# Performance work log

Hardware: AMD Instinct MI355X
Metric: run time of the kernel (lower is better)

The kernel has to match this reference:

```python
import jax, jax.numpy as jnp
from jax import lax

D_MODEL = 1024
BATCH = 8
SEQ = 8192
DEPTH = 1

CTX_LEN = 256
GRID_W = 64
LRU_WIDTH = 512
LRU_HEADS = 8
LRU_HEAD_DIM = LRU_WIDTH // LRU_HEADS
LRU_CONV_W = 4
LRU_CONV_LEFT = 2
LRU_C = 8.0
MLA_HEADS = 8
QK_NOPE_DIM = 64
QK_ROPE_DIM = 32
QK_HEAD_DIM = QK_NOPE_DIM + QK_ROPE_DIM
V_HEAD_DIM = 64
Q_LORA_RANK = 256
KV_LORA_RANK = 128
MLA_WIDTH = MLA_HEADS * V_HEAD_DIM
MLA_SCALE = QK_HEAD_DIM ** -0.5
ROPE_PAIRS_PER_AXIS = QK_ROPE_DIM // 4
ROPE_BASE = 10000.0
Q_BLOCK = 128
MIX_WIDTH = LRU_WIDTH + MLA_WIDTH
OFF_GATE = LRU_WIDTH
OFF_CQ = 2 * LRU_WIDTH
OFF_CKV = OFF_CQ + Q_LORA_RANK
OFF_KR = OFF_CKV + KV_LORA_RANK
IN_PROJ_WIDTH = OFF_KR + QK_ROPE_DIM
D_FF = 2816
FFN_CONV_W = 3
FFN_CONV_LEFT = 1
N_MOD = 6
NORM_EPS = 1e-6


def rms_norm(x, g):
    xf = x.astype(jnp.float32)
    y = xf * lax.rsqrt(jnp.mean(xf * xf, axis=-1, keepdims=True) + NORM_EPS)
    return (y * g.astype(jnp.float32)).astype(x.dtype)


def modulate(h, shift, scale):
    return h * (1 + scale) + shift


def dwconv(x, w, b, left):
    k_width = w.shape[0]
    n = x.shape[1]
    xp = jnp.pad(x, ((0, 0), (left, k_width - 1 - left), (0, 0)))
    out = b
    for k in range(k_width):
        out = out + xp[:, k:k + n] * w[k]
    return out


def axial_rope_tables(n_tokens, dtype):
    rows = n_tokens // GRID_W
    row = jnp.repeat(jnp.arange(rows, dtype=jnp.float32), GRID_W)
    col = jnp.tile(jnp.arange(GRID_W, dtype=jnp.float32), rows)
    inv_freq = ROPE_BASE ** (-jnp.arange(ROPE_PAIRS_PER_AXIS, dtype=jnp.float32) / ROPE_PAIRS_PER_AXIS)
    ang = jnp.concatenate([row[:, None] * inv_freq, col[:, None] * inv_freq], axis=-1)
    return jnp.cos(ang).astype(dtype), jnp.sin(ang).astype(dtype)


def axial_rope(x, cos, sin):
    p = ROPE_PAIRS_PER_AXIS
    xr1, xr2, xc1, xc2 = jnp.split(x, 4, axis=-1)
    cr, cc = cos[..., :p], cos[..., p:]
    sr, sc = sin[..., :p], sin[..., p:]
    return jnp.concatenate([xr1 * cr - xr2 * sr, xr2 * cr + xr1 * sr,
                            xc1 * cc - xc2 * sc, xc2 * cc + xc1 * sc], axis=-1)


def split_in_proj(p):
    return (p[..., :OFF_GATE], p[..., OFF_GATE:OFF_CQ], p[..., OFF_CQ:OFF_CKV],
            p[..., OFF_CKV:OFF_KR], p[..., OFF_KR:IN_PROJ_WIDTH])


def rglru_coeffs(xc, w_a, b_a, w_x, b_x, lam):
    bsz, n, _ = xc.shape
    xh = xc.reshape(bsz, n, LRU_HEADS, LRU_HEAD_DIM)
    r = jax.nn.sigmoid(jnp.einsum('blhi,hij->blhj', xh, w_a).reshape(bsz, n, LRU_WIDTH) + b_a)
    i = jax.nn.sigmoid(jnp.einsum('blhi,hij->blhj', xh, w_x).reshape(bsz, n, LRU_WIDTH) + b_x)
    log_a = -LRU_C * r.astype(jnp.float32) * jax.nn.softplus(-lam.astype(jnp.float32))
    a = jnp.exp(log_a)
    u = jnp.sqrt(-jnp.expm1(2 * log_a)) * (i * xc).astype(jnp.float32)
    return a, u


def linear_scan(a, u, h0, reverse):
    if reverse:
        a, u = jnp.flip(a, 1), jnp.flip(u, 1)
    combine = lambda l, r: (l[0] * r[0], r[0] * l[1] + r[1])
    a_cum, u_cum = lax.associative_scan(combine, (a, u), axis=1)
    h = u_cum if h0 is None else a_cum * h0[:, None, :] + u_cum
    return jnp.flip(h, 1) if reverse else h


def mla_keys_values(ckv, kr, g_kv, w_ukv, cos, sin):
    bsz, n, _ = ckv.shape
    kv = (rms_norm(ckv, g_kv) @ w_ukv).reshape(bsz, n, MLA_HEADS, QK_NOPE_DIM + V_HEAD_DIM)
    k_nope, v = kv[..., :QK_NOPE_DIM], kv[..., QK_NOPE_DIM:]
    if cos is not None:
        kr = axial_rope(kr, cos, sin)
    k_rope = jnp.broadcast_to(kr[:, :, None, :], (bsz, n, MLA_HEADS, QK_ROPE_DIM))
    return jnp.concatenate([k_nope, k_rope], axis=-1), v


def mla_queries(cq, g_q, w_uq, cos, sin):
    bsz, n, _ = cq.shape
    q = (rms_norm(cq, g_q) @ w_uq).reshape(bsz, n, MLA_HEADS, QK_HEAD_DIM)
    q_nope, q_rope = q[..., :QK_NOPE_DIM], q[..., QK_NOPE_DIM:]
    if cos is not None:
        q_rope = axial_rope(q_rope, cos, sin)
    return jnp.concatenate([q_nope, q_rope], axis=-1)


def softmax_attention(q, k, v):
    s = jnp.einsum('bqhd,bkhd->bhqk', q, k).astype(jnp.float32) * MLA_SCALE
    p = jax.nn.softmax(s, axis=-1).astype(v.dtype)
    return jnp.einsum('bhqk,bkhd->bqhd', p, v)


def token_mixers(h_lat, h_ctx, cos, sin, w_in, lru_conv_w, lru_conv_b, lru_w_a, lru_b_a,
                 lru_w_x, lru_b_x, lru_lambda, mla_g_q, mla_w_uq, mla_g_kv, mla_w_ukv, w_out,
                 with_ctx_out):
    bsz, n_lat, _ = h_lat.shape
    n_ctx = h_ctx.shape[1]
    xr_l, gr_l, cq_l, ckv_l, kr_l = split_in_proj(h_lat @ w_in)
    xr_c, gr_c, cq_c, ckv_c, kr_c = split_in_proj(h_ctx @ w_in)

    xcv_l = dwconv(xr_l, lru_conv_w, lru_conv_b, LRU_CONV_LEFT)
    xcv_c = dwconv(xr_c, lru_conv_w, lru_conv_b, LRU_CONV_LEFT)
    lat_states, ctx_states = [], []
    for d, reverse in enumerate((False, True)):
        params_d = (lru_w_a[d], lru_b_a[d], lru_w_x[d], lru_b_x[d], lru_lambda[d])
        a_c, u_c = rglru_coeffs(xcv_c, *params_d)
        h_c = linear_scan(a_c, u_c, None, reverse)
        h0 = h_c[:, 0] if reverse else h_c[:, -1]
        a_l, u_l = rglru_coeffs(xcv_l, *params_d)
        lat_states.append(linear_scan(a_l, u_l, h0, reverse))
        ctx_states.append(h_c)
    y_lru_l = (lat_states[0] + lat_states[1]).astype(h_lat.dtype) * jax.nn.gelu(gr_l)

    k_c, v_c = mla_keys_values(ckv_c, kr_c, mla_g_kv, mla_w_ukv, None, None)
    k_l, v_l = mla_keys_values(ckv_l, kr_l, mla_g_kv, mla_w_ukv, cos, sin)
    q_l = mla_queries(cq_l, mla_g_q, mla_w_uq, cos[:, None], sin[:, None])
    k_all = jnp.concatenate([k_c, k_l], axis=1)
    v_all = jnp.concatenate([v_c, v_l], axis=1)
    n_blocks = n_lat // Q_BLOCK
    q_blocks = q_l.reshape(bsz, n_blocks, Q_BLOCK, MLA_HEADS, QK_HEAD_DIM).swapaxes(0, 1)
    o_blocks = lax.map(lambda qb: softmax_attention(qb, k_all, v_all), q_blocks)
    y_mla_l = o_blocks.swapaxes(0, 1).reshape(bsz, n_lat, MLA_WIDTH)
    y_lat = jnp.concatenate([y_lru_l, y_mla_l], axis=-1) @ w_out
    if not with_ctx_out:
        return y_lat, None

    y_lru_c = (ctx_states[0] + ctx_states[1]).astype(h_ctx.dtype) * jax.nn.gelu(gr_c)
    q_c = mla_queries(cq_c, mla_g_q, mla_w_uq, None, None)
    y_mla_c = softmax_attention(q_c, k_c, v_c).reshape(bsz, n_ctx, MLA_WIDTH)
    y_ctx = jnp.concatenate([y_lru_c, y_mla_c], axis=-1) @ w_out
    return y_lat, y_ctx


def conv_ffn(h, w_up, conv_w, conv_b, w_down):
    up = dwconv(h @ w_up, conv_w, conv_b, FFN_CONV_LEFT)
    u, g = up[..., :D_FF], up[..., D_FF:]
    return (jax.nn.silu(g) * u) @ w_down


def setup_inputs(seed: int = 0) -> dict:
    key = jax.random.key(seed)
    ks = jax.random.split(key, 32)
    L = DEPTH
    f32 = jnp.float32

    def nrm(k, shape, scale):
        return jax.random.normal(k, shape, f32) * scale

    def gain(k, shape):
        return 1.0 + 0.1 * jax.random.normal(k, shape, f32)

    a8 = jax.random.uniform(ks[17], (L, 2, LRU_WIDTH), f32, minval=0.9, maxval=0.999)
    a_base = a8 ** (1.0 / LRU_C)
    lam = jnp.log(a_base) - jnp.log1p(-a_base)
    return {
        "x": nrm(ks[0], (BATCH, SEQ, D_MODEL), 1.0),
        "c": nrm(ks[1], (BATCH, D_MODEL), 1.0),
        "ctx": nrm(ks[2], (BATCH, CTX_LEN, D_MODEL), 1.0),
        "c_ctx": nrm(ks[3], (D_MODEL,), 1.0),
        "w_mod": nrm(ks[4], (L, D_MODEL, N_MOD * D_MODEL), D_MODEL ** -0.5),
        "b_mod": nrm(ks[5], (L, N_MOD * D_MODEL), 0.02),
        "g_pre_mix": gain(ks[6], (L, D_MODEL)),
        "g_post_mix": gain(ks[7], (L, D_MODEL)),
        "g_pre_ffn": gain(ks[8], (L, D_MODEL)),
        "g_post_ffn": gain(ks[9], (L, D_MODEL)),
        "w_in": nrm(ks[10], (L, D_MODEL, IN_PROJ_WIDTH), D_MODEL ** -0.5),
        "lru_conv_w": nrm(ks[11], (L, LRU_CONV_W, LRU_WIDTH), LRU_CONV_W ** -0.5),
        "lru_conv_b": nrm(ks[12], (L, LRU_WIDTH), 0.02),
        "lru_w_a": nrm(ks[13], (L, 2, LRU_HEADS, LRU_HEAD_DIM, LRU_HEAD_DIM), LRU_HEAD_DIM ** -0.5),
        "lru_b_a": nrm(ks[14], (L, 2, LRU_WIDTH), 0.1),
        "lru_w_x": nrm(ks[15], (L, 2, LRU_HEADS, LRU_HEAD_DIM, LRU_HEAD_DIM), LRU_HEAD_DIM ** -0.5),
        "lru_b_x": nrm(ks[16], (L, 2, LRU_WIDTH), 0.1),
        "lru_lambda": lam,
        "mla_g_q": gain(ks[18], (L, Q_LORA_RANK)),
        "mla_w_uq": nrm(ks[19], (L, Q_LORA_RANK, MLA_HEADS * QK_HEAD_DIM), Q_LORA_RANK ** -0.5),
        "mla_g_kv": gain(ks[20], (L, KV_LORA_RANK)),
        "mla_w_ukv": nrm(ks[21], (L, KV_LORA_RANK, MLA_HEADS * (QK_NOPE_DIM + V_HEAD_DIM)), KV_LORA_RANK ** -0.5),
        "w_out": nrm(ks[22], (L, MIX_WIDTH, D_MODEL), MIX_WIDTH ** -0.5),
        "ffn_w_up": nrm(ks[23], (L, D_MODEL, 2 * D_FF), D_MODEL ** -0.5),
        "ffn_conv_w": nrm(ks[24], (L, FFN_CONV_W, 2 * D_FF), FFN_CONV_W ** -0.5),
        "ffn_conv_b": nrm(ks[25], (L, 2 * D_FF), 0.02),
        "ffn_w_down": nrm(ks[26], (L, D_FF, D_MODEL), D_FF ** -0.5),
    }


def reference(x, c, ctx, c_ctx, w_mod, b_mod, g_pre_mix, g_post_mix, g_pre_ffn, g_post_ffn,
              w_in, lru_conv_w, lru_conv_b, lru_w_a, lru_b_a, lru_w_x, lru_b_x, lru_lambda,
              mla_g_q, mla_w_uq, mla_g_kv, mla_w_ukv, w_out, ffn_w_up, ffn_conv_w, ffn_conv_b,
              ffn_w_down):
    n_lat = x.shape[1]
    cos, sin = axial_rope_tables(n_lat, x.dtype)
    xc = ctx
    for l in range(DEPTH):
        last = l == DEPTH - 1
        mod_l = jax.nn.silu(c) @ w_mod[l] + b_mod[l]
        mod_c = jax.nn.silu(c_ctx) @ w_mod[l] + b_mod[l]
        sh1, sc1, gt1, sh2, sc2, gt2 = jnp.split(mod_l[:, None, :], N_MOD, axis=-1)
        csh1, csc1, cgt1, csh2, csc2, cgt2 = jnp.split(mod_c, N_MOD, axis=-1)

        h_l = modulate(rms_norm(x, g_pre_mix[l]), sh1, sc1)
        h_c = modulate(rms_norm(xc, g_pre_mix[l]), csh1, csc1)
        y_l, y_c = token_mixers(h_l, h_c, cos, sin, w_in[l], lru_conv_w[l], lru_conv_b[l],
                                lru_w_a[l], lru_b_a[l], lru_w_x[l], lru_b_x[l], lru_lambda[l],
                                mla_g_q[l], mla_w_uq[l], mla_g_kv[l], mla_w_ukv[l], w_out[l],
                                not last)
        x = x + gt1 * rms_norm(y_l, g_post_mix[l])
        f_l = conv_ffn(modulate(rms_norm(x, g_pre_ffn[l]), sh2, sc2),
                       ffn_w_up[l], ffn_conv_w[l], ffn_conv_b[l], ffn_w_down[l])
        x = x + gt2 * rms_norm(f_l, g_post_ffn[l])

        if not last:
# ... rest of the reference not shown
```

## Files before the change

### kernel.hip

```cpp
#include <hip/hip_runtime.h>
#include <hip/hip_cooperative_groups.h>
#include <cstdio>
#include <cstdint>
namespace cg = cooperative_groups;
#ifndef MK_COOP
#define MK_COOP 1
#endif
namespace pg8 {
#define PG8_LAS __attribute__((address_space(3)))
typedef unsigned short bf16_t;
typedef short bf16x8 __attribute__((ext_vector_type(8)));
typedef float f32x4 __attribute__((ext_vector_type(4)));
typedef unsigned u32x4 __attribute__((ext_vector_type(4)));
constexpr int BM = 256, BK = 64, HALF = 128, HTB = HALF * BK * 2  , STAGE_BYTES = 8 * HTB, NXCD = 8, WGM = 8;

__host__ __device__ __forceinline__ int lds_byte(int r, int c) { const int st = (r >> 4) * 2 + (c >> 5), rr = r & 15, cc = c & 31, ob = rr * 64 + cc * 2; return st * 1024 + (ob ^ (((ob >> 9) & 1) << 5)); }
__host__ __device__ __forceinline__ void stage_rc(int b, int& R, int& C) { const int st = b / 1024, sb = b % 1024, swz = sb ^ (((sb >> 9) & 1) << 5); R = (st >> 1) * 16 + swz / 64; C = (st & 1) * 32 + (swz % 64) / 2; }
__host__ __device__ __forceinline__ int perm32(int rho) { const int n = rho >> 4, i = rho & 15; return 8 * (i >> 2) + 4 * n + (i & 3); }

struct Unit { int pm, pn; };
struct Gemm { const bf16_t* A; const bf16_t* Bt; int M, N, K, lda, ldb; };

struct StaticOrder {
    int nM, nN, nwg, G, c;
// ... 101 lines not shown
        const char* nA = has_next ? (const char*)g.A + (size_t)nxt.pm * tstepA : cA; const char* nB = has_next ? (const char*)g.Bt + (size_t)nxt.pn * tstepB : cB;
        for (int t = 0; t < nt; t += 2) {
            const bool last = (t == nt - 2);
            const char* a1 = cA + (size_t)(t + 1) * kstep;
            const char* a2 = last ? nA : cA + (size_t)(t + 2) * kstep; const char* b2 = last ? nB : cB + (size_t)(t + 2) * kstep;
            const char* a3 = a2 + kstep; const char* b3 = b2 + kstep;
            if (last && has_next) S.a_ready(nxt);
            if constexpr (SP2) {
            PG8_LDB(B0, 0, 0); PG8_LDB(B1, 0, 1); PG8_SCHED; PG8_LDA(At, 0, 0); PG8_STAGE(PG8_SA(1, 1), a1 + hstepA, voffA);
            PG8_WAIT_V(8); PG8_WAIT_L(0); PG8_BAR; PG8_MMA(0, 0, At, B0); PG8_MMA(0, 1, At, B1); PG8_BAR; PG8_SCHED;
            PG8_LDA(At, 0, 1); PG8_STAGE(PG8_SB(0, 0), b2, voffB); PG8_STAGE(PG8_SB(0, 1), b2 + hstepB, voffB); PG8_STAGE(PG8_SA(0, 0), a2, voffA);
            PG8_WAIT_V(8); PG8_WAIT_L(0); PG8_BAR; PG8_MMA(1, 0, At, B0); PG8_MMA(1, 1, At, B1); PG8_BAR; PG8_SCHED;
            PG8_LDB(B0, 1, 0); PG8_LDB(B1, 1, 1); PG8_SCHED; PG8_LDA(At, 1, 0); PG8_STAGE(PG8_SA(0, 1), a2 + hstepA, voffA);
            PG8_WAIT_V(8); PG8_WAIT_L(0); PG8_BAR; PG8_MMA(0, 0, At, B0); PG8_MMA(0, 1, At, B1); PG8_BAR; PG8_SCHED;
            PG8_LDA(At, 1, 1); PG8_STAGE(PG8_SB(1, 0), b3, voffB); PG8_STAGE(PG8_SB(1, 1), b3 + hstepB, voffB); PG8_STAGE(PG8_SA(1, 0), a3, voffA);
            PG8_WAIT_V(8); PG8_WAIT_L(0); PG8_BAR; PG8_MMA(1, 0, At, B0); PG8_MMA(1, 1, At, B1); PG8_BAR; PG8_SCHED;
            } else {
            PG8_LDB(B0, 0, 0); PG8_SCHED; PG8_LDA(At, 0, 0); PG8_STAGE(PG8_SA(1, 1), a1 + hstepA, voffA);
            PG8_WAIT_L(8); PG8_BAR; PG8_WAIT_L(0); PG8_MMA(0, 0, At, B0); PG8_BAR; PG8_SCHED;
            PG8_LDB(B1, 0, 1); PG8_STAGE(PG8_SB(0, 0), b2, voffB);
            PG8_BAR; PG8_WAIT_L(0); PG8_MMA(0, 1, At, B1); PG8_BAR;
            PG8_LDA(At, 0, 1); PG8_STAGE(PG8_SA(0, 0), a2, voffA);
            PG8_BAR; PG8_WAIT_L(0); PG8_MMA(1, 0, At, B0); PG8_BAR; PG8_SCHED;
            PG8_STAGE(PG8_SB(0, 1), b2 + hstepB, voffB);
            PG8_WAIT_V(6); PG8_BAR; PG8_MMA(1, 1, At, B1); PG8_BAR;
            PG8_LDB(B0, 1, 0); PG8_SCHED; PG8_LDA(At, 1, 0); PG8_STAGE(PG8_SA(0, 1), a2 + hstepA, voffA);
            PG8_WAIT_L(8); PG8_BAR; PG8_WAIT_L(0); PG8_MMA(0, 0, At, B0); PG8_BAR; PG8_SCHED;
            PG8_LDB(B1, 1, 1); PG8_STAGE(PG8_SB(1, 0), b3, voffB);
            PG8_BAR; PG8_WAIT_L(0); PG8_MMA(0, 1, At, B1); PG8_BAR;
            PG8_LDA(At, 1, 1); PG8_STAGE(PG8_SA(1, 0), a3, voffA);
            PG8_BAR; PG8_WAIT_L(0); PG8_MMA(1, 0, At, B0); PG8_BAR; PG8_SCHED;
            PG8_STAGE(PG8_SB(1, 1), b3 + hstepB, voffB);
            PG8_WAIT_V(6); PG8_BAR; PG8_MMA(1, 1, At, B1); PG8_BAR;
            }
        }
        if constexpr (ALIGN_EPI) { if (wr == 0) PG8_BAR; }
        if constexpr (!Epi::AFTER_DRAIN) { E(acc, cur, wr, wc, fr, fq); S.done(cur); }
        if (!has_next) break;
#pragma unroll
        for (int a = 0; a < 2; ++a)
#pragma unroll
            for (int b = 0; b < 2; ++b)
#pragma unroll
                for (int m = 0; m < 4; ++m)
#pragma unroll
                    for (int n = 0; n < 2; ++n) acc[a][b][m][n] = (f32x4){0.f, 0.f, 0.f, 0.f};
        cur = nxt; cA = nA; cB = nB; ++ui;
        if constexpr (ALIGN_EPI) { if (wr == 1) PG8_BAR; }
    }
    PG8_WAIT_V(0);
    if constexpr (!ALIGN_EPI) { if (wr == 0) PG8_BAR; }
    PG8_BAR;
    if constexpr (Epi::AFTER_DRAIN) { E.fused(acc, cur, wr, wc, fr, fq, lds, wid, lane); S.done(cur); }
#undef PG8_SA
#undef PG8_SB
#undef PG8_STAGE
#undef PG8_LDA
#undef PG8_LDB
#undef PG8_MMA
#undef PG8_WAIT_V
#undef PG8_WAIT_L
#undef PG8_BAR
#undef PG8_SCHED
}
}
#define LAS __attribute__((address_space(3)))
#define GAS __attribute__((address_space(1)))
typedef unsigned short bf16_t;
typedef short bf16x8 __attribute__((ext_vector_type(8)));
typedef short s16x4 __attribute__((ext_vector_type(4)));
typedef float f32x4 __attribute__((ext_vector_type(4)));
typedef float f32x16 __attribute__((ext_vector_type(16)));
typedef unsigned u32x4 __attribute__((ext_vector_type(4)));
typedef unsigned u32x2 __attribute__((ext_vector_type(2)));
typedef float f32x2 __attribute__((ext_vector_type(2)));

constexpr int NB = 8, SEQ = 8192, DM = 1024, CTX = 256, MLAT = NB * SEQ, MCTX = NB * CTX, MALL = MLAT + MCTX;
constexpr int PW = 1536, KVLEN = CTX + SEQ, DFF = 2816, NMOD = 6 * DM;
constexpr int NCH = 32, CHL = 256;
constexpr float EPS = 1e-6f;
constexpr float QSCALE = 0.10206207261596575f * 1.4426950408889634f;
constexpr size_t MiB = 1u << 20;
constexpr size_t WS_CTL = 0, CTL_BYTES = 2 * MiB;
constexpr size_t WS_MOD = 64 * 1024, WS_SSQ = 512 * 1024, WS_SSKV = 1024 * 1024;
constexpr size_t WS_WIN = 2 * MiB, WS_WQ = 5 * MiB, WS_WKV = 6 * MiB, WS_WG = 7 * MiB, WS_WOUT = 8 * MiB, WS_WUP = 10 * MiB, WS_WDN = 21 * MiB;
constexpr size_t WS_AGG = 27 * MiB, WS_ROPE = 29 * MiB + 512 * 1024;
constexpr size_t WS_R1 = 30 * MiB;
constexpr size_t WS_R2 = 162 * MiB;
constexpr size_t WS_LU = 360 * MiB, WS_K = 624 * MiB, WS_V = 723 * MiB, WS_A2 = 789 * MiB;
constexpr size_t WS_UP = 360 * MiB, WS_G = 712 * MiB, WS_Q = 920 * MiB, WS_END = 1016 * MiB;
constexpr int LDS_BYTES = 139264;

__device__ __forceinline__ unsigned f2bf(float f) { unsigned u = __builtin_bit_cast(unsigned, f); return (u + 0x7fffu + ((u >> 16) & 1u)) >> 16; }
__device__ __forceinline__ unsigned pk2(float lo, float hi) { return f2bf(lo) | (f2bf(hi) << 16); }
__device__ __forceinline__ float bflo(unsigned w) { return __uint_as_float(w << 16); }
__device__ __forceinline__ float bfhi(unsigned w) { return __uint_as_float(w & 0xffff0000u); }
__device__ __forceinline__ float bf2f(bf16_t v) { return __uint_as_float((unsigned)v << 16); }
__device__ __forceinline__ int crow(int r, int hi) { return (r & 3) + 8 * (r >> 2) + 4 * hi; }
__device__ __forceinline__ float wave_sum(float v) {
#pragma unroll
    for (int o = 1; o < 64; o <<= 1) v += __shfl_xor(v, o);
    return v;
}
__device__ __forceinline__ float sigmoidf_(float x) { return __builtin_amdgcn_rcpf(1.f + __builtin_amdgcn_exp2f(-1.4426950408889634f * x)); }
#define LDS_WAIT() asm volatile("s_waitcnt lgkmcnt(0)" ::: "memory")

struct Args { const float* in[27]; float* out; unsigned char* ws; int ph_lo, ph_hi; };
__device__ __forceinline__ const GAS float* argp(int i) {
    const __attribute__((address_space(4))) char* kp = (const __attribute__((address_space(4))) char*)__builtin_amdgcn_kernarg_segment_ptr();
    asm volatile("" : "+s"(kp));
    const float* p = *(const float* const __attribute__((address_space(4)))*)(kp + 8 * i);
    return (const GAS float*)p;
}

template <int ID> __device__ __forceinline__ float wsrc(const GAS float* __restrict__ p0, const GAS float* __restrict__ p1, int n, int k) {
    if (ID == 0) return n < 1440 ? p0[(size_t)k * 1440 + n] : 0.f;
    if (ID == 1) return p0[k] * p1[(size_t)k * 768 + n];
    if (ID == 2) return k < 128 ? p0[k] * p1[(size_t)k * 1024 + n] : 0.f;
    if (ID == 3) { const int h = n >> 8, np = n & 255, mat = np >> 6, j = np & 63, dir = mat >> 1; const GAS float* w = (mat & 1) ? p1 : p0; return w[(size_t)((dir * 8 + h) * 64 + k) * 64 + j]; }
    if (ID == 4) return p0[(size_t)k * 1024 + n];
    if (ID == 5) return p0[(size_t)k * 5632 + n];
    return p0[(size_t)k * 1024 + n];
}
template <int ID> __device__ __forceinline__ void prep_mat(const GAS float* __restrict__ p0, const GAS float* __restrict__ p1, GAS bf16_t* __restrict__ dst, int N, int K, int gtid, int NT) {
    const int items = N * (K / 8);
    for (int it = gtid; it < items; it += NT) {
        const int n = it % N, k8 = it / N;
        u32x4 o;
        o.x = pk2(wsrc<ID>(p0, p1, n, 8 * k8 + 0), wsrc<ID>(p0, p1, n, 8 * k8 + 1)); o.y = pk2(wsrc<ID>(p0, p1, n, 8 * k8 + 2), wsrc<ID>(p0, p1, n, 8 * k8 + 3));
        o.z = pk2(wsrc<ID>(p0, p1, n, 8 * k8 + 4), wsrc<ID>(p0, p1, n, 8 * k8 + 5)); o.w = pk2(wsrc<ID>(p0, p1, n, 8 * k8 + 6), wsrc<ID>(p0, p1, n, 8 * k8 + 7));
        *(GAS u32x4*)(dst + (size_t)n * K + 8 * k8) = o;
    }
}
__device__ __forceinline__ void mod_phase(const GAS float* __restrict__ cvec, const GAS float* __restrict__ cctx, const GAS float* __restrict__ wmod, const GAS float* __restrict__ bmod, GAS float* __restrict__ mod, LAS float* scr, int gw, int NGW, int lane) {
    for (int task = gw; task < 96 * 16; task += NGW) {
        const int cgp = task % 96, kc = task / 96, n = cgp * 64 + lane, k0 = kc * 64;
#pragma unroll
        for (int r = 0; r < 9; ++r) { const float cv = r < 8 ? cvec[r * 1024 + k0 + lane] : cctx[k0 + lane]; scr[r * 64 + lane] = cv / (1.f + __expf(-cv)); }
        LDS_WAIT();
        float acc[9];
#pragma unroll
        for (int r = 0; r < 9; ++r) acc[r] = 0.f;
#pragma unroll 8
        for (int kk = 0; kk < 64; ++kk) { const float w = wmod[(size_t)(k0 + kk) * NMOD + n];
#pragma unroll
            for (int r = 0; r < 9; ++r) acc[r] += scr[r * 64 + kk] * w; }
        const float bias = kc == 0 ? bmod[n] : 0.f;
#pragma unroll
        for (int r = 0; r < 9; ++r) atomicAdd((float*)(mod + r * NMOD + n), acc[r] + bias);
        LDS_WAIT();
    }
}
__device__ __forceinline__ void p1_rows(const GAS float* __restrict__ x, const GAS float* __restrict__ ctx, const GAS float* __restrict__ g, const GAS float* __restrict__ mod, GAS bf16_t* __restrict__ H, int gw, int NGW, int lane) {
    for (int m0 = 2 * gw; m0 < MALL; m0 += 2 * NGW) {
        f32x4 v[2][4]; float ss[2];
#pragma unroll
        for (int r = 0; r < 2; ++r) { const int m = m0 + r; const GAS float* src = m < MLAT ? x + (size_t)m * DM : ctx + (size_t)(m - MLAT) * DM; ss[r] = 0.f;
#pragma unroll
            for (int j = 0; j < 4; ++j) { v[r][j] = *(const GAS f32x4*)(src + 4 * lane + 256 * j); ss[r] += v[r][j].x * v[r][j].x + v[r][j].y * v[r][j].y + v[r][j].z * v[r][j].z + v[r][j].w * v[r][j].w; } }
#pragma unroll
        for (int r = 0; r < 2; ++r) { const int m = m0 + r; const GAS float* md = mod + (m < MLAT ? (m >> 13) : 8) * NMOD;
            const float rs = rsqrtf(wave_sum(ss[r]) * (1.f / DM) + EPS);
#pragma unroll
            for (int j = 0; j < 4; ++j) { const int k = 4 * lane + 256 * j;
                const f32x4 gg = *(const GAS f32x4*)(g + k), sh = *(const GAS f32x4*)(md + k), sc = *(const GAS f32x4*)(md + DM + k);
                const f32x4 y = v[r][j] * rs * gg * (sc + 1.f) + sh;
                u32x2 o; o.x = pk2(y.x, y.y); o.y = pk2(y.z, y.w); *(GAS u32x2*)(H + (size_t)m * DM + k) = o; } }
    }
}
__device__ __forceinline__ void ss_phase(const GAS bf16_t* __restrict__ P, GAS float* __restrict__ ssq, GAS float* __restrict__ sskv, int gw, int NGW, int lane) {
#pragma unroll 4
    for (int m = gw; m < MALL; m += NGW) {
        const u32x2 q = *(const GAS u32x2*)(P + (size_t)m * PW + 1024 + 4 * lane); const unsigned k = *(const GAS unsigned*)(P + (size_t)m * PW + 1280 + 2 * lane);
        float a = bflo(q.x) * bflo(q.x) + bfhi(q.x) * bfhi(q.x) + bflo(q.y) * bflo(q.y) + bfhi(q.y) * bfhi(q.y), c = bflo(k) * bflo(k) + bfhi(k) * bfhi(k);
        a = wave_sum(a); c = wave_sum(c);
        if (lane == 0) { ssq[m] = a; sskv[m] = c; }
    }
}
__device__ __forceinline__ void qpost_phase(const GAS bf16_t* __restrict__ QR, const GAS float* __restrict__ ssq, const GAS float* __restrict__ RT, GAS bf16_t* __restrict__ Q, int gtid, int NT) {
#pragma unroll 4
    for (int task = gtid; task < MLAT * 96; task += NT) {
        const int row = task / 96, c8 = task - row * 96, h = c8 / 12, dc = c8 - h * 12, b = row >> 13, s = row & 8191;
        const float sc = rsqrtf(ssq[row] * (1.f / 256.f) + EPS) * QSCALE;
        const u32x4 mine = *(const GAS u32x4*)(QR + (size_t)row * 768 + 8 * c8);
        float v[8];
#pragma unroll
        for (int j = 0; j < 4; ++j) { v[2 * j] = bflo(mine[j]) * sc; v[2 * j + 1] = bfhi(mine[j]) * sc; }
        if (dc >= 8) { const int fq = dc - 8; const u32x4 oth = *(const GAS u32x4*)(QR + (size_t)row * 768 + 8 * (c8 ^ 1));
// ... 259 lines not shown
            w1.x = pk2(oB1[4 * g] * inv, oB1[4 * g + 1] * inv); w1.y = pk2(oB1[4 * g + 2] * inv, oB1[4 * g + 3] * inv);
            *(GAS u32x2*)(op + 8 * g) = w0; *(GAS u32x2*)(op + 32 + 8 * g) = w1; } }
#undef AT_ISSUE
}
__device__ __forceinline__ void p7_rows(const GAS float* __restrict__ x, const GAS float* __restrict__ g_post, const GAS float* __restrict__ g_pre, GAS float* __restrict__ out, const GAS float* __restrict__ mod, const GAS bf16_t* __restrict__ Y, GAS bf16_t* __restrict__ H2, int gw, int NGW, int lane) {
    for (int m0 = 2 * gw; m0 < MLAT; m0 += 2 * NGW) {
        const GAS float* md = mod + (m0 >> 13) * NMOD;
        f32x4 y[2][4], xv[2][4]; float ss[2];
#pragma unroll
        for (int r = 0; r < 2; ++r) { ss[r] = 0.f;
#pragma unroll
            for (int j = 0; j < 4; ++j) { const u32x2 w = *(const GAS u32x2*)(Y + (size_t)(m0 + r) * DM + 4 * lane + 256 * j); xv[r][j] = *(const GAS f32x4*)(x + (size_t)(m0 + r) * DM + 4 * lane + 256 * j);
                y[r][j] = (f32x4){bflo(w.x), bfhi(w.x), bflo(w.y), bfhi(w.y)}; ss[r] += y[r][j].x * y[r][j].x + y[r][j].y * y[r][j].y + y[r][j].z * y[r][j].z + y[r][j].w * y[r][j].w; } }
#pragma unroll
        for (int r = 0; r < 2; ++r) { const int m = m0 + r;
            const float rs = rsqrtf(wave_sum(ss[r]) * (1.f / DM) + EPS); float s2 = 0.f;
#pragma unroll
            for (int j = 0; j < 4; ++j) { const int k = 4 * lane + 256 * j;
                const f32x4 gg = *(const GAS f32x4*)(g_post + k), gt = *(const GAS f32x4*)(md + 2 * DM + k);
                xv[r][j] = xv[r][j] + gt * (y[r][j] * rs * gg); *(GAS f32x4*)(out + (size_t)m * DM + k) = xv[r][j];
                s2 += xv[r][j].x * xv[r][j].x + xv[r][j].y * xv[r][j].y + xv[r][j].z * xv[r][j].z + xv[r][j].w * xv[r][j].w; }
            const float rs2 = rsqrtf(wave_sum(s2) * (1.f / DM) + EPS);
#pragma unroll
            for (int j = 0; j < 4; ++j) { const int k = 4 * lane + 256 * j;
                const f32x4 gg = *(const GAS f32x4*)(g_pre + k), sh = *(const GAS f32x4*)(md + 3 * DM + k), sc = *(const GAS f32x4*)(md + 4 * DM + k);
                const f32x4 hh = xv[r][j] * rs2 * gg * (sc + 1.f) + sh;
                u32x2 o; o.x = pk2(hh.x, hh.y); o.y = pk2(hh.z, hh.w); *(GAS u32x2*)(H2 + (size_t)m * DM + k) = o; } }
    }
}
__device__ __forceinline__ void p11_rows(const GAS float* __restrict__ g_post, GAS float* __restrict__ out, const GAS float* __restrict__ mod, const GAS bf16_t* __restrict__ Fb, int gw, int NGW, int lane) {
    for (int m0 = 2 * gw; m0 < MLAT; m0 += 2 * NGW) {
        const GAS float* md = mod + (m0 >> 13) * NMOD;
        f32x4 y[2][4], xv[2][4]; float ss[2];
#pragma unroll
        for (int r = 0; r < 2; ++r) { ss[r] = 0.f;
#pragma unroll
            for (int j = 0; j < 4; ++j) { const u32x2 w = *(const GAS u32x2*)(Fb + (size_t)(m0 + r) * DM + 4 * lane + 256 * j); xv[r][j] = *(const GAS f32x4*)(out + (size_t)(m0 + r) * DM + 4 * lane + 256 * j);
                y[r][j] = (f32x4){bflo(w.x), bfhi(w.x), bflo(w.y), bfhi(w.y)}; ss[r] += y[r][j].x * y[r][j].x + y[r][j].y * y[r][j].y + y[r][j].z * y[r][j].z + y[r][j].w * y[r][j].w; } }
#pragma unroll
        for (int r = 0; r < 2; ++r) { const float rs = rsqrtf(wave_sum(ss[r]) * (1.f / DM) + EPS);
#pragma unroll
            for (int j = 0; j < 4; ++j) { const int k = 4 * lane + 256 * j;
                const f32x4 gg = *(const GAS f32x4*)(g_post + k), gt = *(const GAS f32x4*)(md + 5 * DM + k);
                *(GAS f32x4*)(out + (size_t)(m0 + r) * DM + k) = xv[r][j] + gt * (y[r][j] * rs * gg); } }
    }
}
__device__ __forceinline__ void convgate_phase(const GAS float* __restrict__ cw, const GAS float* __restrict__ cb, const GAS bf16_t* __restrict__ UP, GAS bf16_t* __restrict__ G, int half, int gtid, int NT) {
    constexpr int JG = DFF / 8, RG = 32, NTASK = (MLAT / 2 / RG) * JG;
    for (int task = gtid; task < NTASK; task += NT) {
        const int jg = task % JG, rg = task / JG, j0 = jg * 8, r0 = rg * RG, m0 = half * (MLAT / 2) + r0;
        float wu[3][8], wg[3][8], bu[8], bg[8];
#pragma unroll
        for (int k = 0; k < 3; ++k)
#pragma unroll
            for (int i = 0; i < 8; ++i) { wu[k][i] = cw[k * 2 * DFF + j0 + i]; wg[k][i] = cw[k * 2 * DFF + DFF + j0 + i]; }
#pragma unroll
        for (int i = 0; i < 8; ++i) { bu[i] = cb[j0 + i]; bg[i] = cb[DFF + j0 + i]; }
        const GAS bf16_t* up = UP + (size_t)r0 * (2 * DFF) + j0;
        u32x4 pu = {0u, 0u, 0u, 0u}, pg = {0u, 0u, 0u, 0u}, cu, cg_, nu, ng;
        if ((m0 & 8191) != 0) { pu = *(const GAS u32x4*)(up - 2 * DFF); pg = *(const GAS u32x4*)(up - 2 * DFF + DFF); }
        cu = *(const GAS u32x4*)(up); cg_ = *(const GAS u32x4*)(up + DFF);
#pragma unroll 8
        for (int r = 0; r < RG; ++r) {
            const bool nv = (r + 1 < RG) || (((m0 + RG) & 8191) != 0);
            if (nv) { nu = *(const GAS u32x4*)(up + (size_t)(r + 1) * (2 * DFF)); ng = *(const GAS u32x4*)(up + (size_t)(r + 1) * (2 * DFF) + DFF); } else { nu = (u32x4){0u, 0u, 0u, 0u}; ng = nu; }
            float o[8];
#pragma unroll
            for (int i = 0; i < 8; ++i) { const int w_ = i >> 1;
                const float p_u = (i & 1) ? bfhi(pu[w_]) : bflo(pu[w_]), c_u = (i & 1) ? bfhi(cu[w_]) : bflo(cu[w_]), n_u = (i & 1) ? bfhi(nu[w_]) : bflo(nu[w_]);
                const float p_g = (i & 1) ? bfhi(pg[w_]) : bflo(pg[w_]), c_g = (i & 1) ? bfhi(cg_[w_]) : bflo(cg_[w_]), n_g = (i & 1) ? bfhi(ng[w_]) : bflo(ng[w_]);
                const float uv = bu[i] + wu[0][i] * p_u + wu[1][i] * c_u + wu[2][i] * n_u, gv = bg[i] + wg[0][i] * p_g + wg[1][i] * c_g + wg[2][i] * n_g;
                o[i] = gv * __builtin_amdgcn_rcpf(1.f + __builtin_amdgcn_exp2f(-1.4426950408889634f * gv)) * uv; }
            u32x4 w; w.x = pk2(o[0], o[1]); w.y = pk2(o[2], o[3]); w.z = pk2(o[4], o[5]); w.w = pk2(o[6], o[7]);
            *(GAS u32x4*)(G + (size_t)(r0 + r) * DFF + j0) = w;
            pu = cu; pg = cg_; cu = nu; cg_ = ng;
        }
    }
}
constexpr int NPH = 17;
__global__ void __launch_bounds__(512, 2) fwd_kernel(Args a) {
    extern __shared__ __attribute__((aligned(16))) unsigned char lds_raw[];
    LAS unsigned char* lds = (LAS unsigned char*)lds_raw;
    const int lo = a.ph_lo, hi_ = a.ph_hi;
#if MK_COOP
    cg::grid_group grid = cg::this_grid();
#endif
    typedef pg8::EpiBf16<0> EpiB;
    constexpr int MH = MLAT / 2;
#ifndef REPMASK
#define REPMASK 0
#endif
    bool repeated = false;
#pragma unroll 1
    for (int ph = lo; ph < hi_; ++ph) {
        int tid = threadIdx.x; asm volatile("" : "+v"(tid));
        int G = gridDim.x, bx = blockIdx.x; asm volatile("" : "+s"(G), "+s"(bx));
        const int lane = tid & 63, wave = __builtin_amdgcn_readfirstlane(tid >> 6);
        const int vcu = (G % 8 == 0) ? (bx % 8) * (G / 8) + bx / 8 : bx;
        const int gw = vcu * 8 + wave, NGW = G * 8, gtid = bx * 512 + tid, NTH = G * 512;
        unsigned char* ws_ = a.ws; asm volatile("" : "+s"(ws_)); GAS unsigned char* ws = (GAS unsigned char*)ws_;
        GAS float* mod = (GAS float*)(ws + WS_MOD); GAS float* ssq = (GAS float*)(ws + WS_SSQ); GAS float* sskv = (GAS float*)(ws + WS_SSKV);
        GAS bf16_t* Win = (GAS bf16_t*)(ws + WS_WIN); GAS bf16_t* Wq = (GAS bf16_t*)(ws + WS_WQ); GAS bf16_t* Wkv = (GAS bf16_t*)(ws + WS_WKV); GAS bf16_t* Wg = (GAS bf16_t*)(ws + WS_WG);
        GAS bf16_t* Wout = (GAS bf16_t*)(ws + WS_WOUT); GAS bf16_t* Wup = (GAS bf16_t*)(ws + WS_WUP); GAS bf16_t* Wdn = (GAS bf16_t*)(ws + WS_WDN);
        GAS f32x2* AGG = (GAS f32x2*)(ws + WS_AGG); GAS float* RT = (GAS float*)(ws + WS_ROPE);
        GAS bf16_t* H = (GAS bf16_t*)(ws + WS_R1); GAS bf16_t* KVR = H; GAS bf16_t* H2 = H; GAS bf16_t* QR = (GAS bf16_t*)(ws + WS_Q);
        GAS bf16_t* P = (GAS bf16_t*)(ws + WS_R2); GAS bf16_t* Y = P; GAS bf16_t* Fb = P;
        GAS unsigned* LU = (GAS unsigned*)(ws + WS_LU); GAS bf16_t* Kb = (GAS bf16_t*)(ws + WS_K); GAS bf16_t* Vb = (GAS bf16_t*)(ws + WS_V); GAS bf16_t* A2 = (GAS bf16_t*)(ws + WS_A2);
        GAS bf16_t* UP = (GAS bf16_t*)(ws + WS_UP); GAS bf16_t* Gb = (GAS bf16_t*)(ws + WS_G);
        float* outp_ = a.out; asm volatile("" : "+s"(outp_)); GAS float* outp = (GAS float*)outp_;
        pg8::Gemm g{nullptr, nullptr, 0, 0, 0, 0, 0}; GAS bf16_t* O = nullptr; int ldc = 0;
        switch (ph) {
            case 2:  g = pg8::Gemm{(const bf16_t*)(H), (const bf16_t*)(Win), MALL, PW, DM, DM, DM}; O = P; ldc = PW; break;
            case 4:  g = pg8::Gemm{(const bf16_t*)(P + 1024), (const bf16_t*)(Wq), MLAT, 768, 256, PW, 256}; O = QR; ldc = 768; break;
            case 5:  g = pg8::Gemm{(const bf16_t*)(P + 1280), (const bf16_t*)(Wkv), MALL, 1024, 256, PW, 256}; O = KVR; ldc = 1024; break;
            case 8:  g = pg8::Gemm{(const bf16_t*)(A2), (const bf16_t*)(Wout), MLAT, DM, DM, DM, DM}; O = Y; ldc = DM; break;
            case 10: g = pg8::Gemm{(const bf16_t*)(H2), (const bf16_t*)(Wup), MH, 2 * DFF, DM, DM, DM}; O = UP; ldc = 2 * DFF; break;
            case 13: g = pg8::Gemm{(const bf16_t*)(H2 + (size_t)MH * DM), (const bf16_t*)(Wup), MH, 2 * DFF, DM, DM, DM}; O = UP; ldc = 2 * DFF; break;
            case 12: g = pg8::Gemm{(const bf16_t*)(Gb), (const bf16_t*)(Wdn), MH, DM, DFF, DFF, DFF}; O = Fb; ldc = DM; break;
            case 15: g = pg8::Gemm{(const bf16_t*)(Gb), (const bf16_t*)(Wdn), MH, DM, DFF, DFF, DFF}; O = Fb + (size_t)MH * DM; ldc = DM; break;
            default: break;
        }
        if (g.A != nullptr) {
            pg8::StaticOrder S; S.init(g.M, g.N, G, bx); EpiB E{(bf16_t*)O, ldc, nullptr, 0, 0, 1.f};
            pg8::gemm_phase<EpiB, pg8::StaticOrder, true, true>(lds, g, S, E, tid);
        }
#ifndef NGM
#define NGM 0x1ffff
#endif
#define NG(k) ((NGM >> (k)) & 1)
        else if (NG(0) && ph == 0) {
            prep_mat<0>(argp(10), nullptr, Win, 1536, 1024, gtid, NTH); prep_mat<1>(argp(18), argp(19), Wq, 768, 256, gtid, NTH); prep_mat<2>(argp(20), argp(21), Wkv, 1024, 256, gtid, NTH);
            prep_mat<3>(argp(13), argp(15), Wg, 2048, 64, gtid, NTH); prep_mat<4>(argp(22), nullptr, Wout, 1024, 1024, gtid, NTH); prep_mat<5>(argp(23), nullptr, Wup, 5632, 1024, gtid, NTH);
            prep_mat<6>(argp(26), nullptr, Wdn, 1024, 2816, gtid, NTH);
            if (gtid < 1024) { const int pos = gtid >> 3, j = gtid & 7; const float invf[8] = {1.f, 0.31622776601683794f, 0.1f, 0.031622776601683794f, 0.01f, 0.0031622776601683794f, 0.001f, 0.00031622776601683794f};
                const float ang = (float)pos * invf[j]; RT[2 * gtid] = cosf(ang); RT[2 * gtid + 1] = sinf(ang); }
            mod_phase(argp(1), argp(3), argp(4), argp(5), mod, (LAS float*)(lds + wave * 4096), gw, NGW, lane);
        } else if (NG(1) && ph == 1) {
            p1_rows(argp(0), argp(2), argp(6), mod, H, gw, NGW, lane);
        } else if (NG(3) && ph == 3) {
            gates_phase(argp(11), argp(12), argp(14), argp(16), argp(17), lds, P, Wg, LU, AGG, tid, wave, lane);
            ss_phase(P, ssq, sskv, gw, NGW, lane);
        } else if (NG(6) && ph == 6) {
            krope_phase(P, Kb, RT, gtid, NTH); kvpost_phase(KVR, sskv, Kb, Vb, gtid, NTH);
#ifdef REP6
            if (REP6 & 1) { __syncthreads(); scan_agg(LU, AGG, gw, NGW, lane); }
            if (REP6 & 2) { __syncthreads(); krope_phase(P, Kb, RT, gtid, NTH); }
            if (REP6 & 4) { __syncthreads(); }
            if (REP6 & 8) { __syncthreads(); kvpost_phase(KVR, sskv, Kb, Vb, gtid, NTH); }
#endif
        } else if (NG(7) && ph == 7) {
            scan_final(LU, AGG, P, A2, gw, NGW, lane);
#ifdef REP7
            __syncthreads(); scan_final(LU, AGG, P, A2, gw, NGW, lane);
#endif
            const int upb = (NB * 8 * 16 + G - 1) / G, u0 = vcu * upb, u1 = min(NB * 8 * 16, u0 + upb);
            __syncthreads();
            for (int unit = u0; unit < u1; ++unit) { const int bh = unit >> 4, qb = unit & 15; attn_unit(lds, QR, ssq, RT, Kb, Vb, A2, bh >> 3, bh & 7, qb, tid, wave, lane); }
        } else if (NG(9) && ph == 9) {
            p7_rows(argp(0), argp(7), argp(8), outp, mod, Y, H2, gw, NGW, lane);
        } else if (NG(11) && (ph == 11 || ph == 14)) {
            convgate_phase(argp(24), argp(25), UP, Gb, ph == 14 ? 1 : 0, gtid, NTH);
        } else if (NG(16) && ph == 16) {
            p11_rows(argp(9), outp, mod, Fb, gw, NGW, lane);
        }
        __syncthreads();
#if MK_COOP
        if (ph + 1 < hi_ && ph != 3 && ph != 4) grid.sync();
#endif
        if (REPMASK) { if (((REPMASK >> ph) & 1) && !repeated) { repeated = true; --ph; } else repeated = false; }
    }
}

extern "C" void kernel_launch(void* const* d_in, const int* in_sizes, int n_in, void* d_out, int out_size, void* d_ws, size_t ws_size, hipStream_t stream) {
    static int grid = 0;
    if (grid == 0) {
        if (n_in != 27 || out_size != MLAT * DM || ws_size < WS_END) { fprintf(stderr, "kernel_launch: unexpected shapes (n_in %d, out %d, ws %zu)\n", n_in, out_size, ws_size); grid = -1; return; }
        int dev = 0, cus = 0, per_cu = 0;
        if (hipGetDevice(&dev) != hipSuccess || hipDeviceGetAttribute(&cus, hipDeviceAttributeMultiprocessorCount, dev) != hipSuccess) { grid = -1; return; }
        if (hipFuncSetAttribute((const void*)fwd_kernel, hipFuncAttributeMaxDynamicSharedMemorySize, LDS_BYTES) != hipSuccess) { fprintf(stderr, "kernel_launch: hipFuncSetAttribute failed\n"); grid = -1; return; }
        if (hipOccupancyMaxActiveBlocksPerMultiprocessor(&per_cu, (const void*)fwd_kernel, 512, LDS_BYTES) != hipSuccess || per_cu < 1) { fprintf(stderr, "kernel_launch: occupancy query says %d\n", per_cu); }
        (void)hipGetLastError();
        grid = cus;
    }
    if (grid < 0) return;
    (void)hipMemsetAsync((char*)d_ws + WS_CTL, 0, CTL_BYTES, stream);
    Args a{};
    for (int i = 0; i < 27; ++i) a.in[i] = (const float*)d_in[i];
    a.out = (float*)d_out; a.ws = (unsigned char*)d_ws;
#if MK_COOP
    a.ph_lo = 0; a.ph_hi = NPH;
    void* args[] = {&a};
    hipError_t e = hipLaunchCooperativeKernel((const void*)fwd_kernel, dim3(grid), dim3(512), args, LDS_BYTES, stream);
    if (e != hipSuccess) fprintf(stderr, "kernel_launch: cooperative launch failed: %s (grid %d)\n", hipGetErrorString(e), grid);
#else
    for (int p = 0; p < NPH; ++p) { a.ph_lo = p; a.ph_hi = p + 1; hipLaunchKernelGGL(fwd_kernel, dim3(grid), dim3(512), LDS_BYTES, stream, a); }
#endif
}
```

Before: 4.470 ms.

## Replace cooperative grid.sync with hierarchical per-XCD atomic barrier

Adds a two-level grid barrier that first gathers workgroups within each XCD on per-XCD counters, then has one leader per XCD arrive at a top-level counter before releasing the local waiters. It replaces every grid.sync after phase 0, with the goal of cutting cross-die atomic traffic and barrier latency between the many phases of the persistent kernel. Per-XCD membership is counted at kernel start and cached in LDS. A spin cap and timeout flag guard against deadlock, but they add complexity and could silently break ordering if the cap is hit.

```diff
diff --git a/kernel.hip b/kernel.hip
--- a/kernel.hip
+++ b/kernel.hip
@@ -207,7 +207,7 @@
 constexpr float QSCALE = 0.10206207261596575f * 1.4426950408889634f;
 constexpr size_t MiB = 1u << 20;
 constexpr size_t WS_CTL = 0, CTL_BYTES = 2 * MiB;
-constexpr size_t WS_MOD = 64 * 1024, WS_SSQ = 512 * 1024, WS_SSKV = 1024 * 1024;
+constexpr size_t WS_MOD = 64 * 1024, WS_SSQ = 512 * 1024, WS_SSKV = 1024 * 1024, WS_BAR = 1600 * 1024;
 constexpr size_t WS_WIN = 2 * MiB, WS_WQ = 5 * MiB, WS_WKV = 6 * MiB, WS_WG = 7 * MiB, WS_WOUT = 8 * MiB, WS_WUP = 10 * MiB, WS_WDN = 21 * MiB;
 constexpr size_t WS_AGG = 27 * MiB, WS_ROPE = 29 * MiB + 512 * 1024;
 constexpr size_t WS_R1 = 30 * MiB;
@@ -215,6 +215,7 @@
 constexpr size_t WS_LU = 360 * MiB, WS_K = 624 * MiB, WS_V = 723 * MiB, WS_A2 = 789 * MiB;
 constexpr size_t WS_UP = 360 * MiB, WS_G = 712 * MiB, WS_Q = 920 * MiB, WS_END = 1016 * MiB;
 constexpr int LDS_BYTES = 139264;
+constexpr int LDS_MISC = 131072 + 64;
 
 __device__ __forceinline__ unsigned f2bf(float f) { unsigned u = __builtin_bit_cast(unsigned, f); return (u + 0x7fffu + ((u >> 16) & 1u)) >> 16; }
 __device__ __forceinline__ unsigned pk2(float lo, float hi) { return f2bf(lo) | (f2bf(hi) << 16); }
@@ -229,6 +230,74 @@
 }
 __device__ __forceinline__ float sigmoidf_(float x) { return __builtin_amdgcn_rcpf(1.f + __builtin_amdgcn_exp2f(-1.4426950408889634f * x)); }
 #define LDS_WAIT() asm volatile("s_waitcnt lgkmcnt(0)" ::: "memory")
+#define XB_TMO      128
+#define XB_XCNT(j)  (256  + 64 * (j))
+#define XB_XSUB(j)  (1280 + 64 * (j))
+#define XB_XGEN(j)  (2304 + 64 * (j))
+#define XB_TOP      3328
+#define XB_TOPGEN   3392
+#define XCD_BAR_WORDS 3456
+#define XB_SPIN_CAP (1u << 18)
+
+__device__ __forceinline__ unsigned xb_ld(unsigned* p)              { return __hip_atomic_load(p, __ATOMIC_RELAXED, __HIP_MEMORY_SCOPE_AGENT); }
+__device__ __forceinline__ unsigned xb_add(unsigned* p, unsigned v) { return __hip_atomic_fetch_add(p, v, __ATOMIC_RELAXED, __HIP_MEMORY_SCOPE_AGENT); }
+__device__ __forceinline__ unsigned xb_xcc_id() { return (unsigned)__builtin_amdgcn_s_getreg((3 << 11) | 20) & 0xFu; }
+#define XB_SPIN(cond, bar) do { unsigned _sp = 0; while (cond) { __builtin_amdgcn_s_sleep(1); \
+    if ((++_sp & 255u) == 0u) { if (xb_ld(&(bar)[XB_TMO])) break; if (_sp > XB_SPIN_CAP) { atomicAdd(&(bar)[XB_TMO], 1u); break; } } } } while (0)
+
+struct XcdBarrier {
+    unsigned* bar; unsigned x;
+    volatile LAS unsigned* st;
+};
+
+__device__ __forceinline__ XcdBarrier xcd_barrier_post(unsigned* bar, volatile LAS unsigned* st) {
+    XcdBarrier b; b.bar = bar; b.x = xb_xcc_id(); b.st = st;
+    if (threadIdx.x == 0) (void)xb_add(&bar[XB_XCNT(b.x)], 1u);
+    return b;
+}
+__device__ __forceinline__ void xcd_barrier_complete(unsigned* bar, unsigned x, unsigned& nloc, unsigned& nx) {
+    const unsigned G = gridDim.x * gridDim.y * gridDim.z;
+    unsigned sum, cnt, mine, sp = 0u;
+    for (;;) {
+        sum = 0u; cnt = 0u; mine = 0u;
+#pragma unroll
+        for (unsigned j = 0; j < 16; ++j) { const unsigned c = xb_ld(&bar[XB_XCNT(j)]); sum += c; cnt += (c > 0u) ? 1u : 0u; mine = (j == x) ? c : mine; }
+        if (sum == G) break;
+        __builtin_amdgcn_s_sleep(1);
+        if ((++sp & 255u) == 0u) { if (xb_ld(&bar[XB_TMO])) break; if (sp > XB_SPIN_CAP) { atomicAdd(&bar[XB_TMO], 1u); break; } }
+    }
+    nloc = mine > 0u ? mine : 1u; nx = cnt > 0u ? cnt : 1u;
+}
+
+__device__ __forceinline__ void xcd_barrier(const XcdBarrier& b) {
+    asm volatile("s_waitcnt vmcnt(0)" ::: "memory");
+    __syncthreads();
+    if (threadIdx.x == 0) {
+        unsigned* bar = b.bar;
+        __builtin_amdgcn_s_waitcnt(0);
+        unsigned nloc = b.st[0], nx = b.st[1];
+        if (nloc == 0u) { xcd_barrier_complete(bar, b.x, nloc, nx); b.st[0] = nloc; b.st[1] = nx; }
+        const unsigned old = xb_add(&bar[XB_XSUB(b.x)], 1u);
+        const unsigned gen = old / nloc;
+        if (old + 1u == (gen + 1u) * nloc) {
+            __builtin_amdgcn_fence(__ATOMIC_RELEASE, "agent");
+            asm volatile("s_waitcnt vmcnt(0)" ::: "memory");
+            const unsigned og = xb_add(&bar[XB_TOP], 1u);
+            const unsigned tg = og / nx;
+            if (og + 1u == (tg + 1u) * nx) xb_add(&bar[XB_TOPGEN], 1u);
+            else XB_SPIN(xb_ld(&bar[XB_TOPGEN]) == tg, bar);
+            __builtin_amdgcn_fence(__ATOMIC_ACQUIRE, "agent");
+            xb_add(&bar[XB_XGEN(b.x)], 1u);
+            asm volatile("s_waitcnt vmcnt(0)" ::: "memory");
+        } else {
+            XB_SPIN(xb_ld(&bar[XB_XGEN(b.x)]) == gen, bar);
+            __builtin_amdgcn_fence(__ATOMIC_ACQUIRE, "agent");
+            asm volatile("s_waitcnt vmcnt(0)" ::: "memory");
+        }
+    }
+    __syncthreads();
+}
+
 
 struct Args { const float* in[27]; float* out; unsigned char* ws; int ph_lo, ph_hi; };
 __device__ __forceinline__ const GAS float* argp(int i) {
@@ -654,6 +723,12 @@
     extern __shared__ __attribute__((aligned(16))) unsigned char lds_raw[];
     LAS unsigned char* lds = (LAS unsigned char*)lds_raw;
     const int lo = a.ph_lo, hi_ = a.ph_hi;
+    {
+        volatile LAS unsigned* st0 = (volatile LAS unsigned*)(lds + LDS_MISC);
+        if (threadIdx.x < 2) st0[threadIdx.x] = 0u;
+        __syncthreads();
+        (void)xcd_barrier_post((unsigned*)(a.ws + WS_BAR), st0);
+    }
 #if MK_COOP
     cg::grid_group grid = cg::this_grid();
 #endif
@@ -737,7 +812,10 @@
         }
         __syncthreads();
 #if MK_COOP
-        if (ph + 1 < hi_ && ph != 3 && ph != 4) grid.sync();
+        if (ph + 1 < hi_ && ph != 3 && ph != 4) {
+            if (ph == 0) grid.sync();
+            else { XcdBarrier xb; xb.bar = (unsigned*)(ws_ + WS_BAR); xb.x = xb_xcc_id(); xb.st = (volatile LAS unsigned*)(lds + LDS_MISC); xcd_barrier(xb); }
+        }
 #endif
         if (REPMASK) { if (((REPMASK >> ph) & 1) && !repeated) { repeated = true; --ph; } else repeated = false; }
     }
```

Measured after the change: 4.221 ms. 1.06x faster.
